# Kernel optimization log

Measured on AMD Instinct MI355X. Metric: run time of the kernel, lower is better.

Reference implementation:

```python
"""One inference step (DEPTH layers) of a hybrid chunk-causal streaming encoder.

Each layer is a single sandwich-normalised mixer sub-layer with two parallel
branches fed by ONE combined input projection of the pre-normed input:
  A) differential attention (8 heads, two softmax maps per head, learned lambda,
     per-head RMSNorm, T5 relative-position bias shared by all layers,
     block-causal chunk mask with CHUNK=64), times a SiLU gate path;
  B) short gated convolution  B * conv3(C * h), causal depthwise width-3 conv,
     times a SiLU gate path.
Each branch is projected to D_MODEL, the two are merged by per-channel sigmoid
gates computed from the input, then one output projection; the post-norm of
that is added to the residual.

Inputs:
  x_prompt   (BATCH, SEQ, D_MODEL)          first chunks of new streams, positions 0..SEQ-1
  x_sample   (DEC_BATCH, DEC_SEQ, D_MODEL)  next frames of running streams, positions PAST_LEN..
  cache_k    (DEPTH, DEC_BATCH, PAST_LEN, N_HEADS, 2*D_QK)  cached [k1|k2] rows
  cache_v    (DEPTH, DEC_BATCH, PAST_LEN, N_HEADS, D_V)     cached value rows
  state_conv (DEPTH, DEC_BATCH, CONV_K-1, CONV_W)           last 2 conv input rows
  + weights.
Output tuple:
  (y_prompt      (BATCH, SEQ, D_MODEL),
   y_sample      (DEC_BATCH, DEC_SEQ, D_MODEL),
   new_k_prompt  (DEPTH, BATCH, SEQ, N_HEADS, 2*D_QK),
   new_v_prompt  (DEPTH, BATCH, SEQ, N_HEADS, D_V),
   new_conv_prompt (DEPTH, BATCH, CONV_K-1, CONV_W),
   new_k_sample  (DEPTH, DEC_BATCH, DEC_SEQ, N_HEADS, 2*D_QK),
   new_v_sample  (DEPTH, DEC_BATCH, DEC_SEQ, N_HEADS, D_V),
   new_conv_sample (DEPTH, DEC_BATCH, CONV_K-1, CONV_W))
"""
import math
import jax, jax.numpy as jnp
from jax import lax
import numpy as np

D_MODEL = 2048
BATCH = 4
SEQ = 2048
DEPTH = 1
DEC_BATCH = 32
DEC_SEQ = 16
PAST_LEN = 2048

CHUNK = 64
N_HEADS = 8
D_QK = 64
D_V = 2 * D_QK
ATT_W = N_HEADS * D_V
CONV_W = D_MODEL // 2
CONV_K = 3
NUM_BUCKETS = 32
MAX_DISTANCE = 128
Q_BLOCK = 128
EPS = 1e-6
SPLIT_SIZES = (N_HEADS * 2 * D_QK,
               N_HEADS * 2 * D_QK,
               ATT_W,
               ATT_W,
               CONV_W,
               CONV_W,
               CONV_W,
               CONV_W,
               D_MODEL,
               D_MODEL)
N_IN = sum(SPLIT_SIZES)
SPLIT_IDX = tuple(int(i) for i in np.cumsum(SPLIT_SIZES)[:-1])


def rmsnorm(x, g):
    xf = x.astype(jnp.float32)
    xf = xf * lax.rsqrt(jnp.mean(xf * xf, axis=-1, keepdims=True) + EPS)
    return xf.astype(x.dtype) * g


def rel_bucket(rel):
    """T5 bidirectional bucketing of rel = key_pos - query_pos."""
    half = NUM_BUCKETS // 2
    max_exact = half // 2
    ret = (rel > 0).astype(jnp.int32) * half
    n = jnp.abs(rel)
    nf = jnp.maximum(n, 1).astype(jnp.float32)
    large = max_exact + (jnp.log(nf / max_exact) / math.log(MAX_DISTANCE / max_exact)
                         * (half - max_exact)).astype(jnp.int32)
    large = jnp.minimum(large, half - 1)
    return ret + jnp.where(n < max_exact, n, large)


def diff_attend(q, k, v, qpos, kpos, lam, rel_bias):
    """q (B,Tq,H,2*D_QK), k (B,Tk,H,2*D_QK), v (B,Tk,H,D_V) -> (B,Tq,H,D_V)."""
    bias = rel_bias[rel_bucket(kpos[None, :] - qpos[:, None])]
    bias = jnp.transpose(bias, (2, 0, 1)).astype(jnp.float32)
    mask = (kpos[None, :] // CHUNK) <= (qpos[:, None] // CHUNK)
    scale = 1.0 / math.sqrt(D_QK)

    def probs(qa, ka):
        s = jnp.einsum('bqhd,bkhd->bhqk', qa, ka).astype(jnp.float32) * scale + bias
        s = jnp.where(mask, s, jnp.finfo(jnp.float32).min)
        return jax.nn.softmax(s, axis=-1)

    a = probs(q[..., :D_QK], k[..., :D_QK]) - lam * probs(q[..., D_QK:], k[..., D_QK:])
    return jnp.einsum('bhqk,bkhe->bqhe', a.astype(v.dtype), v)


def attend_prompt(q, k, v, lam, rel_bias):
    """Sweep 128-query blocks over the full prompt (no history)."""
    b, t = q.shape[0], q.shape[1]
    nb = t // Q_BLOCK
    qb = q.reshape(b, nb, Q_BLOCK, N_HEADS, 2 * D_QK).transpose(1, 0, 2, 3, 4)
    starts = jnp.arange(nb, dtype=jnp.int32) * Q_BLOCK
    kpos = jnp.arange(t, dtype=jnp.int32)

    def blk(args):
        qi, s0 = args
        qpos = s0 + jnp.arange(Q_BLOCK, dtype=jnp.int32)
        return diff_attend(qi, k, v, qpos, kpos, lam, rel_bias)

    o = lax.map(blk, (qb, starts))
    return o.transpose(1, 0, 2, 3, 4).reshape(b, t, N_HEADS, D_V)


def short_conv(u, state, w):
    """Causal depthwise width-3 conv. u (B,T,C), state (B,K-1,C), w (K,C)."""
    t = u.shape[1]
    p = jnp.concatenate([state, u], axis=1)
    y = w[0] * p[:, 0:t] + w[1] * p[:, 1:t + 1] + w[2] * p[:, 2:t + 2]
    return y, p[:, -(CONV_K - 1):]


def mixer_layer(x, past_k, past_v, conv_state, is_prompt, lam, lam_init,
                norm_pre, norm_post, w_in, head_norm, conv_w,
                w_proj_attn, w_proj_conv, w_out, rel_bias):
    b, t, _ = x.shape
    xn = rmsnorm(x, norm_pre)
    p = jnp.einsum('btd,dn->btn', xn, w_in)
    q, k, v, za, bg, cg, h, zc, ga, gc = jnp.split(p, SPLIT_IDX, axis=-1)
    q = q.reshape(b, t, N_HEADS, 2 * D_QK)
    k = k.reshape(b, t, N_HEADS, 2 * D_QK)
    v = v.reshape(b, t, N_HEADS, D_V)
    if is_prompt:
        o = attend_prompt(q, k, v, lam, rel_bias)
    else:
        k_all = jnp.concatenate([past_k, k], axis=1)
        v_all = jnp.concatenate([past_v, v], axis=1)
        past = past_k.shape[1]
        qpos = past + jnp.arange(t, dtype=jnp.int32)
        kpos = jnp.arange(past + t, dtype=jnp.int32)
        o = diff_attend(q, k_all, v_all, qpos, kpos, lam, rel_bias)
    o = rmsnorm(o, head_norm) * (1.0 - lam_init)
    ya = jnp.einsum('bte,ed->btd', o.reshape(b, t, ATT_W) * jax.nn.silu(za), w_proj_attn)
    yc, new_conv = short_conv(cg * h, conv_state, conv_w)
    yc = jnp.einsum('btc,cd->btd', bg * yc * jax.nn.silu(zc), w_proj_conv)
    y = jnp.einsum('btd,de->bte', jax.nn.sigmoid(ga) * ya + jax.nn.sigmoid(gc) * yc, w_out)
    return x + rmsnorm(y, norm_post), k, v, new_conv


def setup_inputs(seed: int = 0) -> dict:
    key = jax.random.key(seed)
    ks = jax.random.split(key, 20)
    f32 = jnp.float32
    nrm = lambda k, s, sc: jax.random.normal(k, s, f32) * sc
    return {
        "x_prompt": nrm(ks[0], (BATCH, SEQ, D_MODEL), 1.0),
        "x_sample": nrm(ks[1], (DEC_BATCH, DEC_SEQ, D_MODEL), 1.0),
        "cache_k": nrm(ks[2], (DEPTH, DEC_BATCH, PAST_LEN, N_HEADS, 2 * D_QK), 1.0),
        "cache_v": nrm(ks[3], (DEPTH, DEC_BATCH, PAST_LEN, N_HEADS, D_V), 1.0),
        "state_conv": nrm(ks[4], (DEPTH, DEC_BATCH, CONV_K - 1, CONV_W), 1.0),
        "norm_pre": 1.0 + nrm(ks[5], (DEPTH, D_MODEL), 0.02),
        "norm_post": 1.0 + nrm(ks[6], (DEPTH, D_MODEL), 0.02),
        "w_in": nrm(ks[7], (DEPTH, D_MODEL, N_IN), D_MODEL ** -0.5),
        "lambda_q1": nrm(ks[8], (DEPTH, D_QK), 0.1),
        "lambda_k1": nrm(ks[9], (DEPTH, D_QK), 0.1),
        "lambda_q2": nrm(ks[10], (DEPTH, D_QK), 0.1),
        "lambda_k2": nrm(ks[11], (DEPTH, D_QK), 0.1),
        "head_norm": 1.0 + nrm(ks[12], (DEPTH, D_V), 0.02),
        "conv_w": nrm(ks[13], (DEPTH, CONV_K, CONV_W), CONV_K ** -0.5),
        "w_proj_attn": nrm(ks[14], (DEPTH, ATT_W, D_MODEL), ATT_W ** -0.5),
        "w_proj_conv": nrm(ks[15], (DEPTH, CONV_W, D_MODEL), CONV_W ** -0.5),
        "w_out": nrm(ks[16], (DEPTH, D_MODEL, D_MODEL), D_MODEL ** -0.5),
        "rel_bias": nrm(ks[17], (NUM_BUCKETS, N_HEADS), 0.5),
    }


def reference(x_prompt, x_sample, cache_k, cache_v, state_conv, norm_pre, norm_post,
              w_in, lambda_q1, lambda_k1, lambda_q2, lambda_k2, head_norm, conv_w,
              w_proj_attn, w_proj_conv, w_out, rel_bias):
    xp, xs = x_prompt, x_sample
    kp_l, vp_l, cp_l, ks_l, vs_l, cs_l = [], [], [], [], [], []
    zero_conv = jnp.zeros((xp.shape[0], CONV_K - 1, CONV_W), xp.dtype)
    for l in range(DEPTH):
        lam_init = 0.8 - 0.6 * math.exp(-0.3 * l)
        lam = (jnp.exp(jnp.sum(lambda_q1[l].astype(jnp.float32) * lambda_k1[l].astype(jnp.float32)))
               - jnp.exp(jnp.sum(lambda_q2[l].astype(jnp.float32) * lambda_k2[l].astype(jnp.float32)))
               + lam_init)
        weights = (norm_pre[l], norm_post[l], w_in[l], head_norm[l], conv_w[l],
                   w_proj_attn[l], w_proj_conv[l], w_out[l], rel_bias)
        xp, kp, vp, cp = mixer_layer(xp, None, None, zero_conv, True, lam, lam_init, *weights)
        xs, ksm, vsm, csm = mixer_layer(xs, cache_k[l], cache_v[l], state_conv[l], False,
                                        lam, lam_init, *weights)
        kp_l.append(kp); vp_l.append(vp); cp_l.append(cp)
        ks_l.append(ksm); vs_l.append(vsm); cs_l.append(csm)
    new_k_prompt = jnp.stack(kp_l, axis=0)
    new_v_prompt = jnp.stack(vp_l, axis=0)
    new_conv_prompt = jnp.stack(cp_l, axis=0)
    new_k_sample = jnp.stack(ks_l, axis=0)
    new_v_sample = jnp.stack(vs_l, axis=0)
    new_conv_sample = jnp.stack(cs_l, axis=0)
    return (xp, xs, new_k_prompt, new_v_prompt, new_conv_prompt,
            new_k_sample, new_v_sample, new_conv_sample)
```

## Files before the change

### kernel.hip

```cpp
#include <hip/hip_runtime.h>
#include <cstdio>
#include <cstdint>

#ifndef MK_N_LAUNCHES
#define MK_N_LAUNCHES 1
#endif
#define PROBE_LO -1
#define PROBE_HI -1
#define PROBE_MODE 0

constexpr int D_MODEL = 2048, BATCH = 4, SEQ = 2048, DEC_BATCH = 32, DEC_SEQ = 16, PAST = 2048, NH = 8, DQK = 64, DV = 128, ATT_W = 1024, CONV_W = 1024, N_IN = 12288;
constexpr int MP = BATCH * SEQ, MS = DEC_BATCH * DEC_SEQ, M = MP + MS;
constexpr float EPS = 1e-6f, LOG2E = 1.4426950408889634f, QSCALE = 0.125f * LOG2E, LAM_INIT = 0.2f;
constexpr size_t O_YP = 0, O_YS = O_YP + (size_t)MP * D_MODEL, O_KP = O_YS + (size_t)MS * D_MODEL, O_VP = O_KP + (size_t)MP * 1024, O_CP = O_VP + (size_t)MP * 1024,
                 O_KS = O_CP + (size_t)BATCH * 2 * CONV_W, O_VS = O_KS + (size_t)MS * 1024, O_CS = O_VS + (size_t)MS * 1024, O_END = O_CS + (size_t)DEC_BATCH * 2 * CONV_W;

constexpr size_t MiB = 1u << 20;
constexpr size_t WS_CTL = 0, CTL_ZERO_BYTES = 1 * MiB;
constexpr size_t WS_W1T = 2 * MiB, WS_W3T = 50 * MiB, WS_W4T = 58 * MiB, WS_XN = 66 * MiB, WS_QB = 100 * MiB, WS_KB = 117 * MiB, WS_VB = 134 * MiB,
                 WS_A3 = 151 * MiB, WS_U = 185 * MiB, WS_RB = 202 * MiB, WS_S2 = 236 * MiB, WS_MB = 270 * MiB, WS_Y = 304 * MiB, WS_END = 372 * MiB;
constexpr int CW_TMO = 0, CW_BAR = 4096;

constexpr int RING_BYTES = 131072, LDSCTL_OFF = RING_BYTES, MISC_OFF = LDSCTL_OFF + 320, TAB_OFF = LDSCTL_OFF + 512, HN_OFF = TAB_OFF + 1024, LDS_BYTES = 147456;
constexpr int NWAVES = 8;

#define GAS __attribute__((address_space(1)))
#define LAS __attribute__((address_space(3)))
typedef unsigned short bf16_t;
typedef short bf16x8 __attribute__((ext_vector_type(8)));
typedef short s16x4 __attribute__((ext_vector_type(4)));
typedef float f32x4 __attribute__((ext_vector_type(4)));
typedef float f32x16 __attribute__((ext_vector_type(16)));
typedef unsigned u32x4 __attribute__((ext_vector_type(4)));
typedef unsigned u32x2 __attribute__((ext_vector_type(2)));
typedef float f32x2_t __attribute__((ext_vector_type(2)));
typedef __bf16 bf16x2_t __attribute__((ext_vector_type(2)));
typedef GAS unsigned gu32;
#define RLX_AGENT __ATOMIC_RELAXED, __HIP_MEMORY_SCOPE_AGENT
#define LDS_WAIT() asm volatile("s_waitcnt lgkmcnt(0)" ::: "memory")
#define VM_WAIT() asm volatile("s_waitcnt vmcnt(0)" ::: "memory")

__device__ __forceinline__ unsigned pk_bf16(float lo, float hi) { f32x2_t v = {lo, hi}; bf16x2_t b = __builtin_convertvector(v, bf16x2_t); return __builtin_bit_cast(unsigned, b); }
__device__ __forceinline__ float bf_lo(unsigned w) { return __uint_as_float(w << 16); }
__device__ __forceinline__ float bf_hi(unsigned w) { return __uint_as_float(w & 0xffff0000u); }
__device__ __forceinline__ float fast_exp2(float x) { return __builtin_amdgcn_exp2f(x); }
__device__ __forceinline__ float fast_rcp(float x) { return __builtin_amdgcn_rcpf(x); }
__device__ __forceinline__ float sigmoidf_(float x) { x = fminf(fmaxf(x, -30.f), 30.f); return fast_rcp(1.f + fast_exp2(-x * LOG2E)); }
__device__ __forceinline__ float siluf_(float x) { return x * sigmoidf_(x); }

__host__ __device__ __forceinline__ int orig_col(int v) {
    if (v < 4096) return v;
    const int vl = v & 255;
    if (v < 8192) { const int j = (v - 4096) >> 8, bj = vl >> 7, wc = (vl >> 5) & 3, fq = (vl >> 3) & 3, n = (vl >> 2) & 1, e = vl & 3; return 4096 + 1024 * (2 * bj + n) + 64 * j + 16 * wc + 4 * fq + e; }
    const int j = (v - 8192) >> 8, bj = vl >> 7; return 8192 + 2048 * bj + 128 * j + (vl & 127);
}

namespace pg8 {
#define PG8_LAS __attribute__((address_space(3)))
constexpr int BM = 256, BK = 64, HALF = 128, HTB = HALF * BK * 2, STAGE_BYTES = 8 * HTB, NXCD = 8, WGM = 8;
__host__ __device__ __forceinline__ int lds_byte(int r, int c) { const int st = (r >> 4) * 2 + (c >> 5), rr = r & 15, cc = c & 31, ob = rr * 64 + cc * 2; return st * 1024 + (ob ^ (((ob >> 9) & 1) << 5)); }
__host__ __device__ __forceinline__ void stage_rc(int b, int& R, int& C) { const int st = b / 1024, sb = b % 1024, swz = sb ^ (((sb >> 9) & 1) << 5); R = (st >> 1) * 16 + swz / 64; C = (st & 1) * 32 + (swz % 64) / 2; }
__host__ __device__ __forceinline__ int perm32(int rho) { const int n = rho >> 4, i = rho & 15; return 8 * (i >> 2) + 4 * n + (i & 3); }
struct Unit { int pm, pn; };
struct Gemm { const bf16_t* A; const bf16_t* Bt; int M, N, K; };
struct StaticOrder {
    int nM, nN, nwg, G, c, limit;
    __host__ __device__ void init(int M_, int N_, int G_, int c_) { nM = M_ / BM; nN = N_ / BM; nwg = nM * nN; G = G_; c = c_; limit = nwg; }
    __host__ __device__ void unit_of(int L, Unit& u) const {
        int wgid = L; { const int q = nwg / NXCD, r = nwg % NXCD, xcd = wgid % NXCD, off = wgid / NXCD; wgid = (xcd < r ? xcd * (q + 1) : r * (q + 1) + (xcd - r) * q) + off; }
        const int nig = WGM * nN, gid = wgid / nig, fm = gid * WGM, gsz = (nM - fm) < WGM ? (nM - fm) : WGM;
        u.pm = fm + ((wgid % nig) % gsz); u.pn = (wgid % nig) / gsz;
    }
    __host__ __device__ bool next(int i, Unit& u) const {
        const long L = (long)i * G + c; if (L >= limit) return false;
        int wgid = (int)L; { const int q = nwg / NXCD, r = nwg % NXCD, xcd = wgid % NXCD, off = wgid / NXCD; wgid = (xcd < r ? xcd * (q + 1) : r * (q + 1) + (xcd - r) * q) + off; }
        const int nig = WGM * nN, gid = wgid / nig, fm = gid * WGM, gsz = (nM - fm) < WGM ? (nM - fm) : WGM;
        u.pm = fm + ((wgid % nig) % gsz); u.pn = (wgid % nig) / gsz; return true;
    }
    __device__ __forceinline__ void a_ready(const Unit&) const {}
    __device__ __forceinline__ void done(const Unit&) const {}
};

struct Epi1 {
    static constexpr bool PERM = true, AFTER_DRAIN = false, HAS_MID = false; static constexpr int MID_T = 0;
    bf16_t *Qb, *Kb, *Vb, *A3, *U, *R, *S2; float* out;
    __device__ __forceinline__ void mid(f32x4 (&)[2][2][4][2], const Unit&, int, int, int, int) const {}
    __device__ __forceinline__ void operator()(const f32x4 (&acc)[2][2][4][2], const Unit& u, int wr, int wc, int fr, int fq) const {
        const int row0 = u.pm * BM + wr * 64 + fr, pn = u.pn, cl = wc * 32 + 8 * fq;
        if (pn < 4) {
#pragma unroll
            for (int ai = 0; ai < 2; ++ai)
#pragma unroll
                for (int m = 0; m < 4; ++m) { bf16_t* rp = Qb + (size_t)(row0 + ai * HALF + m * 16) * 1024 + pn * 256 + cl;
#pragma unroll
                    for (int bj = 0; bj < 2; ++bj) { const f32x4 v0 = acc[ai][bj][m][0] * QSCALE, v1 = acc[ai][bj][m][1] * QSCALE;
                        u32x4 w; w.x = pk_bf16(v0[0], v0[1]); w.y = pk_bf16(v0[2], v0[3]); w.z = pk_bf16(v1[0], v1[1]); w.w = pk_bf16(v1[2], v1[3]); *(u32x4*)(rp + bj * HALF) = w; } }
        } else if (pn < 12) {
            const bool isk = pn < 8; const int ct = (isk ? pn - 4 : pn - 8) * 256 + cl;
            bf16_t* B = isk ? Kb : Vb;
            float* O = (u.pm < MP / BM) ? out + (isk ? O_KP : O_VP) : out + (isk ? O_KS : O_VS) - (size_t)MP * 1024;
#pragma unroll
            for (int ai = 0; ai < 2; ++ai)
#pragma unroll
                for (int m = 0; m < 4; ++m) { const size_t ro = (size_t)(row0 + ai * HALF + m * 16) * 1024 + ct;
#pragma unroll
                    for (int bj = 0; bj < 2; ++bj) { const f32x4 v0 = acc[ai][bj][m][0], v1 = acc[ai][bj][m][1];
                        *(f32x4*)(O + ro + bj * HALF) = v0; *(f32x4*)(O + ro + bj * HALF + 4) = v1;
                        u32x4 w; w.x = pk_bf16(v0[0], v0[1]); w.y = pk_bf16(v0[2], v0[3]); w.z = pk_bf16(v1[0], v1[1]); w.w = pk_bf16(v1[2], v1[3]); *(u32x4*)(B + ro + bj * HALF) = w; } }
        } else if (pn < 16) {
#pragma unroll
            for (int ai = 0; ai < 2; ++ai)
#pragma unroll
                for (int m = 0; m < 4; ++m) { bf16_t* rp = A3 + (size_t)(row0 + ai * HALF + m * 16) * 2048 + (pn - 12) * 256 + cl;
#pragma unroll
                    for (int bj = 0; bj < 2; ++bj) { const f32x4 a = acc[ai][bj][m][0], b = acc[ai][bj][m][1];
                        u32x4 w; w.x = pk_bf16(siluf_(a[0]), siluf_(a[1])); w.y = pk_bf16(siluf_(a[2]), siluf_(a[3])); w.z = pk_bf16(siluf_(b[0]), siluf_(b[1])); w.w = pk_bf16(siluf_(b[2]), siluf_(b[3]));
                        *(u32x4*)(rp + bj * HALF) = w; } }
        } else if (pn < 32) {
            const int ch0 = (pn - 16) * 64 + wc * 16 + 4 * fq;
#pragma unroll
            for (int ai = 0; ai < 2; ++ai)
#pragma unroll
                for (int m = 0; m < 4; ++m) { const size_t row = (size_t)(row0 + ai * HALF + m * 16);
                    const f32x4 bg = acc[ai][0][m][0], cg = acc[ai][0][m][1], hh = acc[ai][1][m][0], zc = acc[ai][1][m][1];
                    const f32x4 uu = cg * hh; u32x2 wu; wu.x = pk_bf16(uu[0], uu[1]); wu.y = pk_bf16(uu[2], uu[3]); *(u32x2*)(U + row * 1024 + ch0) = wu;
                    u32x2 wg; wg.x = pk_bf16(bg[0] * siluf_(zc[0]), bg[1] * siluf_(zc[1])); wg.y = pk_bf16(bg[2] * siluf_(zc[2]), bg[3] * siluf_(zc[3])); *(u32x2*)(A3 + row * 2048 + 1024 + ch0) = wg; }
        } else {
            const int ch0 = (pn - 32) * 128 + cl;
#pragma unroll
            for (int ai = 0; ai < 2; ++ai)
#pragma unroll
                for (int m = 0; m < 4; ++m) { const size_t ro = (size_t)(row0 + ai * HALF + m * 16) * 2048 + ch0; float rr[8], ss[8];
#pragma unroll
                    for (int n = 0; n < 2; ++n)
#pragma unroll
                        for (int e = 0; e < 4; ++e) { const float ga = fminf(fmaxf(acc[ai][0][m][n][e], -30.f), 30.f), gc = fminf(fmaxf(acc[ai][1][m][n][e], -30.f), 30.f);
                            const float ea = 1.f + fast_exp2(-ga * LOG2E), ec = 1.f + fast_exp2(-gc * LOG2E); rr[4 * n + e] = ec * fast_rcp(ea); ss[4 * n + e] = fast_rcp(ec); }
                    u32x4 w; w.x = pk_bf16(rr[0], rr[1]); w.y = pk_bf16(rr[2], rr[3]); w.z = pk_bf16(rr[4], rr[5]); w.w = pk_bf16(rr[6], rr[7]); *(u32x4*)(R + ro) = w;
                    u32x4 s; s.x = pk_bf16(ss[0], ss[1]); s.y = pk_bf16(ss[2], ss[3]); s.z = pk_bf16(ss[4], ss[5]); s.w = pk_bf16(ss[6], ss[7]); *(u32x4*)(S2 + ro) = s; }
        }
    }
};
struct Epi3 {
    static constexpr bool PERM = true, AFTER_DRAIN = false, HAS_MID = true; static constexpr int MID_T = 16;
    const bf16_t *R, *S2; bf16_t* Mb;
    __device__ __forceinline__ void mid(f32x4 (&acc)[2][2][4][2], const Unit& u, int wr, int wc, int fr_, int fq_) const {
        int fr = fr_, fq = fq_; asm volatile("" : "+v"(fr), "+v"(fq));
        const bf16_t* base = R + (size_t)(u.pm * BM + wr * 64 + fr) * 2048 + (u.pn * BM + wc * 32 + 8 * fq);
#pragma unroll
        for (int ai = 0; ai < 2; ++ai)
#pragma unroll
            for (int mp = 0; mp < 2; ++mp) {
#pragma unroll
                for (int mm = 0; mm < 2; ++mm) { const int m = 2 * mp + mm; const bf16_t* rp = base + (size_t)(ai * HALF + m * 16) * 2048;
#pragma unroll
                    for (int bj = 0; bj < 2; ++bj) { const u32x4 w = *(const u32x4*)(rp + bj * HALF);
                        acc[ai][bj][m][0] *= (f32x4){bf_lo(w.x), bf_hi(w.x), bf_lo(w.y), bf_hi(w.y)}; acc[ai][bj][m][1] *= (f32x4){bf_lo(w.z), bf_hi(w.z), bf_lo(w.w), bf_hi(w.w)}; } }
                asm volatile("" ::: "memory"); }
    }
    __device__ __forceinline__ void operator()(const f32x4 (&acc)[2][2][4][2], const Unit& u, int wr, int wc, int fr_, int fq_) const {
        int fr = fr_, fq = fq_; asm volatile("" : "+v"(fr), "+v"(fq));
        const size_t ro0 = (size_t)(u.pm * BM + wr * 64 + fr) * 2048 + (u.pn * BM + wc * 32 + 8 * fq);
#pragma unroll
        for (int ai = 0; ai < 2; ++ai)
#pragma unroll
            for (int mp = 0; mp < 2; ++mp) {
#pragma unroll
                for (int mm = 0; mm < 2; ++mm) { const int m = 2 * mp + mm; const size_t ro = ro0 + (size_t)(ai * HALF + m * 16) * 2048;
#pragma unroll
                    for (int bj = 0; bj < 2; ++bj) { const u32x4 s = *(const u32x4*)(S2 + ro + bj * HALF); const f32x4 a = acc[ai][bj][m][0], b = acc[ai][bj][m][1];
                        u32x4 w; w.x = pk_bf16(a[0] * bf_lo(s.x), a[1] * bf_hi(s.x)); w.y = pk_bf16(a[2] * bf_lo(s.y), a[3] * bf_hi(s.y)); w.z = pk_bf16(b[0] * bf_lo(s.z), b[1] * bf_hi(s.z)); w.w = pk_bf16(b[2] * bf_lo(s.w), b[3] * bf_hi(s.w));
                        *(u32x4*)(Mb + ro + bj * HALF) = w; } }
                asm volatile("" ::: "memory"); }
    }
    __device__ __forceinline__ void tail_mid(f32x4 (&acc)[2], int row, int col) const {
#pragma unroll
        for (int n = 0; n < 2; ++n) { const u32x2 r = *(const u32x2*)(R + (size_t)row * 2048 + col + 16 * n); acc[n] *= (f32x4){bf_lo(r.x), bf_hi(r.x), bf_lo(r.y), bf_hi(r.y)}; }
    }
    __device__ __forceinline__ void tail_out(const f32x4 (&acc)[2], int row, int col) const {
#pragma unroll
        for (int n = 0; n < 2; ++n) { const size_t ro = (size_t)row * 2048 + col + 16 * n; const u32x2 t = *(const u32x2*)(S2 + ro);
            u32x2 w; w.x = pk_bf16(acc[n][0] * bf_lo(t.x), acc[n][1] * bf_hi(t.x)); w.y = pk_bf16(acc[n][2] * bf_lo(t.y), acc[n][3] * bf_hi(t.y)); *(u32x2*)(Mb + ro) = w; }
    }
};
struct EpiY {
    static constexpr bool PERM = true, AFTER_DRAIN = false, HAS_MID = false; static constexpr int MID_T = 0;
    bf16_t* Y;
    __device__ __forceinline__ void mid(f32x4 (&)[2][2][4][2], const Unit&, int, int, int, int) const {}
    __device__ __forceinline__ void operator()(const f32x4 (&acc)[2][2][4][2], const Unit& u, int wr, int wc, int fr, int fq) const {
        const int row0 = u.pm * BM + wr * 64 + fr, col0 = u.pn * BM + wc * 32 + 8 * fq;
#pragma unroll
        for (int ai = 0; ai < 2; ++ai)
#pragma unroll
            for (int m = 0; m < 4; ++m) { bf16_t* rp = Y + (size_t)(row0 + ai * HALF + m * 16) * 2048 + col0;
#pragma unroll
                for (int bj = 0; bj < 2; ++bj) { const f32x4 a = acc[ai][bj][m][0], b = acc[ai][bj][m][1];
                    u32x4 w; w.x = pk_bf16(a[0], a[1]); w.y = pk_bf16(a[2], a[3]); w.z = pk_bf16(b[0], b[1]); w.w = pk_bf16(b[2], b[3]); *(u32x4*)(rp + bj * HALF) = w; } }
    }
    __device__ __forceinline__ void tail_mid(f32x4 (&)[2], int, int) const {}
    __device__ __forceinline__ void tail_out(const f32x4 (&acc)[2], int row, int col) const {
#pragma unroll
        for (int n = 0; n < 2; ++n) { u32x2 w; w.x = pk_bf16(acc[n][0], acc[n][1]); w.y = pk_bf16(acc[n][2], acc[n][3]); *(u32x2*)(Y + (size_t)row * 2048 + col + 16 * n) = w; }
    }
};

template <class Epi, class Sched, bool ALIGN_EPI = false, bool SP2 = false>
__device__ __forceinline__ void gemm_phase(PG8_LAS unsigned char* lds, const Gemm g, const Sched& S, const Epi& E) {
    const int tid = threadIdx.x, wid = __builtin_amdgcn_readfirstlane(tid >> 6), lane = tid & 63, wr = wid >> 2, wc = wid & 3, fr = lane & 15, fq = lane >> 4;
    const int K = g.K, nt = K / BK;
    unsigned voffA[2], voffB[2];
#pragma unroll
    for (int i = 0; i < 2; ++i) { int R, C; stage_rc(tid * 16 + i * 8192, R, C); const int Rb = Epi::PERM ? ((R & ~31) + perm32(R & 31)) : R;
        voffA[i] = (unsigned)(R * K + C) * 2u; voffB[i] = (unsigned)(Rb * K + C) * 2u; }
    const size_t kstep = (size_t)(BK * 2);
    const size_t hstep = (size_t)HALF * K * 2;
    const size_t tstep = 2 * hstep;
    const unsigned ldsw = (unsigned)wid * 1024u;
    const int aoff = lds_byte(wr * 64 + fr, fq * 8), boff = lds_byte(wc * 32 + fr, fq * 8);
#define PG8_SA(b, h) (((b) * 2 + (h)) * HTB)
#define PG8_SB(b, h) ((4 + (b) * 2 + (h)) * HTB)
#define PG8_STAGE(bufoff, gbase, voff) do { _Pragma("unroll") for (int _i = 0; _i < 2; ++_i) \
        __builtin_amdgcn_global_load_lds((const unsigned*)((const char*)(gbase) + (voff)[_i]), (PG8_LAS unsigned*)(lds + (bufoff) + ldsw + _i * 8192), 16, 0, 0); } while (0)
#define PG8_LDA(dst, b, h) do { _Pragma("unroll") for (int m = 0; m < 4; ++m) _Pragma("unroll") for (int k = 0; k < 2; ++k) dst[m][k] = *(const PG8_LAS bf16x8*)(lds + PG8_SA(b, h) + aoff + m * 2048 + k * 1024); } while (0)
#define PG8_LDB(dst, b, h) do { _Pragma("unroll") for (int n = 0; n < 2; ++n) _Pragma("unroll") for (int k = 0; k < 2; ++k) dst[n][k] = *(const PG8_LAS bf16x8*)(lds + PG8_SB(b, h) + boff + n * 2048 + k * 1024); } while (0)
#define PG8_MMA(ai, bj, At, Bt) do { __builtin_amdgcn_s_setprio(1); _Pragma("unroll") for (int m = 0; m < 4; ++m) _Pragma("unroll") for (int n = 0; n < 2; ++n) _Pragma("unroll") for (int k = 0; k < 2; ++k) \
        acc[ai][bj][m][n] = __builtin_amdgcn_mfma_f32_16x16x32_bf16(Bt[n][k], At[m][k], acc[ai][bj][m][n], 0, 0, 0); __builtin_amdgcn_s_setprio(0); } while (0)
#define PG8_WAIT_V(n) asm volatile("s_waitcnt vmcnt(" #n ")" ::: "memory")
#define PG8_WAIT_L(n) asm volatile("s_waitcnt lgkmcnt(" #n ")" ::: "memory")
#define PG8_BAR __builtin_amdgcn_s_barrier()
#define PG8_SCHED __builtin_amdgcn_sched_barrier(0)
    Unit cur, nxt; int ui = 0;
    if (!S.next(0, cur)) return;
    f32x4 acc[2][2][4][2];
#pragma unroll
    for (int a = 0; a < 2; ++a)
#pragma unroll
        for (int b = 0; b < 2; ++b)
#pragma unroll
            for (int m = 0; m < 4; ++m)
#pragma unroll
                for (int n = 0; n < 2; ++n) acc[a][b][m][n] = (f32x4){0.f, 0.f, 0.f, 0.f};
    bf16x8 At[4][2], B0[2][2], B1[2][2];
    const char* cA = (const char*)g.A + (size_t)cur.pm * tstep; const char* cB = (const char*)g.Bt + (size_t)cur.pn * tstep;
    S.a_ready(cur);
    if constexpr (SP2) {
        PG8_STAGE(PG8_SB(0, 0), cB, voffB); PG8_STAGE(PG8_SB(0, 1), cB + hstep, voffB); PG8_STAGE(PG8_SA(0, 0), cA, voffA); PG8_STAGE(PG8_SA(0, 1), cA + hstep, voffA);
        if (wr == 1) PG8_BAR;
        PG8_WAIT_V(2); PG8_BAR;
        PG8_STAGE(PG8_SB(1, 0), cB + kstep, voffB); PG8_STAGE(PG8_SA(1, 0), cA + kstep, voffA); PG8_STAGE(PG8_SB(1, 1), cB + hstep + kstep, voffB);
        PG8_WAIT_V(6); PG8_BAR;
    } else {
        PG8_STAGE(PG8_SB(0, 0), cB, voffB); PG8_STAGE(PG8_SA(0, 0), cA, voffA); PG8_STAGE(PG8_SB(0, 1), cB + hstep, voffB); PG8_STAGE(PG8_SA(0, 1), cA + hstep, voffA);
        if (wr == 1) PG8_BAR;
        PG8_WAIT_V(4); PG8_BAR;
        PG8_STAGE(PG8_SB(1, 0), cB + kstep, voffB); PG8_STAGE(PG8_SA(1, 0), cA + kstep, voffA); PG8_STAGE(PG8_SB(1, 1), cB + hstep + kstep, voffB);
        PG8_WAIT_V(6); PG8_BAR;
// ... 475 lines not shown
    __syncthreads();
    for (int t = 0; t < NTC; t += 2) {
        SAMPLE_TILE(t);
        store_tile_f32(R1, lds + L_K + TILEB, lds + L_V + TILEB, tid);
        if (t + 3 < NTC) load_tile_f32(R1, ck, cv, (t + 3) * 64, h, tid);
        __syncthreads();
        SAMPLE_TILE(t + 1);
        if (t + 2 < NTC) { store_tile_f32(R0, lds + L_K, lds + L_V, tid); if (t + 4 < NTC) load_tile_f32(R0, ck, cv, (t + 4) * 64, h, tid); }
        else { TileRegs RN; load_tile_bf16(RN, F.KB(), F.VB(), rowq, h, tid, DEC_SEQ); store_tile_bf16(RN, lds + L_K, lds + L_V, tid); }
        __syncthreads();
    }
    SAMPLE_TILE(NTC);
    __syncthreads();
#undef SAMPLE_TILE
    l += __shfl_xor(l, 32);
    const float inv = 1.f / l;
    LAS float* stg = (LAS float*)(lds + L_K);
    if (r32 < 16) {
#pragma unroll
        for (int g = 0; g < 4; ++g) { const f32x4 v = {o[0][4 * g] * inv, o[0][4 * g + 1] * inv, o[0][4 * g + 2] * inv, o[0][4 * g + 3] * inv};
            *(LAS f32x4*)(stg + (map * 16 + r32) * 128 + 32 * c + 8 * g + 4 * hi) = v; }
    }
    __syncthreads();
    {
        const int q = tid >> 5, d4 = (tid & 31) * 4;
        const f32x4 s1 = *(LAS const f32x4*)(stg + q * 128 + d4), s2 = *(LAS const f32x4*)(stg + (16 + q) * 128 + d4);
        f32x4 v = s1 - s2 * lam; float ssq = (v.x * v.x + v.y * v.y) + (v.z * v.z + v.w * v.w);
#pragma unroll
        for (int x = 1; x < 32; x <<= 1) ssq += __shfl_xor(ssq, x);
        const float rs = 1.f / sqrtf(ssq * (1.f / DV) + EPS); const f32x4 hv = *(LAS const f32x4*)(hn + d4);
        bf16_t* ap = F.A3() + (rowq + q) * 2048 + h * 128 + d4; const u32x2 z = *(const u32x2*)ap;
        u32x2 w; w.x = pk_bf16(v.x * rs * hv.x * bf_lo(z.x), v.y * rs * hv.y * bf_hi(z.x)); w.y = pk_bf16(v.z * rs * hv.z * bf_lo(z.y), v.w * rs * hv.w * bf_hi(z.y));
        *(u32x2*)ap = w;
    }
    __syncthreads();
}
#undef MFMA32
}

__device__ __forceinline__ void unpack8(const u32x4 w, float (&f)[8]) { f[0] = bf_lo(w.x); f[1] = bf_hi(w.x); f[2] = bf_lo(w.y); f[3] = bf_hi(w.y); f[4] = bf_lo(w.z); f[5] = bf_hi(w.z); f[6] = bf_lo(w.w); f[7] = bf_hi(w.w); }
__device__ __forceinline__ void conv_phase(Frame& F, int widx, int nwg) {
    const int NTH = nwg * NWAVES * 64; const int gt = widx * (NWAVES * 64) + F.tid;
    const bf16_t* U = F.U(); bf16_t* A3 = F.A3();
    for (int it = gt; it < (M / 8) * 128; it += NTH) {
        const int row0 = (it >> 7) * 8, c8 = (it & 127) * 8;
        int t0, T; const float* st = nullptr; float* oc;
        if (row0 < MP) { t0 = row0 & (SEQ - 1); T = SEQ; oc = F.out + O_CP + (size_t)(row0 >> 11) * 2 * CONV_W; }
        else { const int sr = row0 - MP; t0 = sr & (DEC_SEQ - 1); T = DEC_SEQ; st = F.sconv + (size_t)(sr >> 4) * 2 * CONV_W; oc = F.out + O_CS + (size_t)(sr >> 4) * 2 * CONV_W; }
        u32x4 uw[10], gw[8];
#pragma unroll
        for (int i = 0; i < 8; ++i) { uw[i + 2] = *(const u32x4*)(U + (size_t)(row0 + i) * 1024 + c8); gw[i] = *(const u32x4*)(A3 + (size_t)(row0 + i) * 2048 + 1024 + c8); }
        float um2[8], um1[8];
        if (t0 >= 2) { uw[0] = *(const u32x4*)(U + (size_t)(row0 - 2) * 1024 + c8); uw[1] = *(const u32x4*)(U + (size_t)(row0 - 1) * 1024 + c8); unpack8(uw[0], um2); unpack8(uw[1], um1); }
        else if (st) { const f32x4 a = *(const f32x4*)(st + c8), b = *(const f32x4*)(st + c8 + 4), c = *(const f32x4*)(st + CONV_W + c8), d = *(const f32x4*)(st + CONV_W + c8 + 4);
            um2[0] = a.x; um2[1] = a.y; um2[2] = a.z; um2[3] = a.w; um2[4] = b.x; um2[5] = b.y; um2[6] = b.z; um2[7] = b.w; um1[0] = c.x; um1[1] = c.y; um1[2] = c.z; um1[3] = c.w; um1[4] = d.x; um1[5] = d.y; um1[6] = d.z; um1[7] = d.w; }
        else {
#pragma unroll
            for (int e = 0; e < 8; ++e) { um2[e] = 0.f; um1[e] = 0.f; } }
        float w0[8], w1[8], w2[8];
        { const f32x4 a = *(const f32x4*)(F.convw + c8), b = *(const f32x4*)(F.convw + c8 + 4); w0[0] = a.x; w0[1] = a.y; w0[2] = a.z; w0[3] = a.w; w0[4] = b.x; w0[5] = b.y; w0[6] = b.z; w0[7] = b.w; }
        { const f32x4 a = *(const f32x4*)(F.convw + CONV_W + c8), b = *(const f32x4*)(F.convw + CONV_W + c8 + 4); w1[0] = a.x; w1[1] = a.y; w1[2] = a.z; w1[3] = a.w; w1[4] = b.x; w1[5] = b.y; w1[6] = b.z; w1[7] = b.w; }
        { const f32x4 a = *(const f32x4*)(F.convw + 2 * CONV_W + c8), b = *(const f32x4*)(F.convw + 2 * CONV_W + c8 + 4); w2[0] = a.x; w2[1] = a.y; w2[2] = a.z; w2[3] = a.w; w2[4] = b.x; w2[5] = b.y; w2[6] = b.z; w2[7] = b.w; }
#pragma unroll
        for (int i = 0; i < 8; ++i) {
            float uc[8], gg[8], y[8]; unpack8(uw[i + 2], uc); unpack8(gw[i], gg);
#pragma unroll
            for (int e = 0; e < 8; ++e) y[e] = gg[e] * (w0[e] * um2[e] + w1[e] * um1[e] + w2[e] * uc[e]);
            u32x4 w; w.x = pk_bf16(y[0], y[1]); w.y = pk_bf16(y[2], y[3]); w.z = pk_bf16(y[4], y[5]); w.w = pk_bf16(y[6], y[7]); *(u32x4*)(A3 + (size_t)(row0 + i) * 2048 + 1024 + c8) = w;
            const int t = t0 + i;
            if (t >= T - 2) { float* op = oc + (size_t)(t - (T - 2)) * CONV_W + c8; *(f32x4*)op = (f32x4){uc[0], uc[1], uc[2], uc[3]}; *(f32x4*)(op + 4) = (f32x4){uc[4], uc[5], uc[6], uc[7]}; }
#pragma unroll
            for (int e = 0; e < 8; ++e) { um2[e] = um1[e]; um1[e] = uc[e]; }
        }
    }
}
__device__ __forceinline__ void p2_attention(Frame& F) {
    float s1 = 0.f, s2 = 0.f;
    for (int i = 0; i < DQK; ++i) { s1 += F.lq1[i] * F.lk1[i]; s2 += F.lq2[i] * F.lk2[i]; }
    const float lam = expf(s1) - expf(s2) + LAM_INIT;
    if (F.tid < DV) ((LAS float*)(F.lds + HN_OFF))[F.tid] = F.hnorm[F.tid] * (1.f - LAM_INIT);
    __syncthreads();
    if (F.G == 256) {
        const int bx = blockIdx.x, idx = bx >> 3, gi = (bx & 7) * 16 + (idx >> 1);
        const int bh = gi >> 2, sq = gi & 3;
        if ((idx & 1) == 0) {
            if (F.mode == 0 || F.mode == 1) for (int i = 0; i < 2; ++i) att::sample_unit(F, gi >> 2, (2 * gi + i) & 7, lam);
            if (F.mode == 0 || F.mode == 1) att::prompt_unit(F, bh >> 3, bh & 7, 1 + sq, lam);
        } else {
            if (F.mode == 0 || F.mode == 2 || F.mode == 3) conv_phase(F, gi, 128);
            if (F.mode == 0 || F.mode == 2) for (int i = 0; i < 3; ++i) {
                const int qb = (i == 0) ? ((sq == 3) ? 11 : 15 - sq) : (i == 1) ? ((sq == 0) ? 12 : (sq == 1) ? 8 : (sq == 2) ? 9 : 10) : ((sq == 0) ? 0 : 4 + sq);
                att::prompt_unit(F, bh >> 3, bh & 7, qb, lam); }
        }
    } else {
        conv_phase(F, F.vcu, F.G);
        for (int u = F.vcu; u < DEC_BATCH * NH; u += F.G) att::sample_unit(F, u >> 3, u & 7, lam);
        for (int u = F.vcu; u < BATCH * NH * 16; u += F.G) { const int bh = u >> 4, sq = u & 15; att::prompt_unit(F, bh >> 3, bh & 7, sq, lam); }
    }
}
__device__ __forceinline__ void p5_post(Frame& F) {
    const int gw = F.vcu * NWAVES + F.wave, NGW = F.G * NWAVES;
    for (int m = gw; m < M; m += NGW) {
        const GAS u32x4* yr = (const GAS u32x4*)(F.Y() + (size_t)m * D_MODEL) + F.lane;
        const float* xrow = (m < MP) ? F.xp + (size_t)m * D_MODEL : F.xs + (size_t)(m - MP) * D_MODEL;
        float* orow = (m < MP) ? F.out + O_YP + (size_t)m * D_MODEL : F.out + O_YS + (size_t)(m - MP) * D_MODEL;
        u32x4 yw[4]; f32x4 xv[4][2]; float s = 0.f;
#pragma unroll
        for (int j = 0; j < 4; ++j) { yw[j] = yr[64 * j]; const GAS f32x4* xr = (const GAS f32x4*)(xrow + 512 * j + 8 * F.lane); xv[j][0] = xr[0]; xv[j][1] = xr[1]; }
        float y[4][8];
#pragma unroll
        for (int j = 0; j < 4; ++j) { y[j][0] = bf_lo(yw[j].x); y[j][1] = bf_hi(yw[j].x); y[j][2] = bf_lo(yw[j].y); y[j][3] = bf_hi(yw[j].y); y[j][4] = bf_lo(yw[j].z); y[j][5] = bf_hi(yw[j].z); y[j][6] = bf_lo(yw[j].w); y[j][7] = bf_hi(yw[j].w);
#pragma unroll
            for (int e = 0; e < 8; ++e) s += y[j][e] * y[j][e]; }
        const float rs = 1.f / sqrtf(wave_sum(s) * (1.f / D_MODEL) + EPS);
#pragma unroll
        for (int j = 0; j < 4; ++j) { const GAS f32x4* gr = (const GAS f32x4*)(F.npost + 512 * j + 8 * F.lane); const f32x4 g0 = gr[0], g1 = gr[1];
            GAS f32x4* op = (GAS f32x4*)(orow + 512 * j + 8 * F.lane);
            op[0] = xv[j][0] + (f32x4){y[j][0], y[j][1], y[j][2], y[j][3]} * rs * g0; op[1] = xv[j][1] + (f32x4){y[j][4], y[j][5], y[j][6], y[j][7]} * rs * g1; }
    }
}

constexpr int N_LAUNCHES = MK_N_LAUNCHES, PER_PHASE = 6;
struct Args { const float* in[18]; float* out; unsigned char* ws; int ph_lo, ph_hi, li, pad; };
__global__ void __launch_bounds__(NWAVES * 64, 2) mk_fwd(Args args) {
    extern __shared__ __attribute__((aligned(16))) unsigned char lds[];
    Frame F;
    F.lds = (LAS unsigned char*)lds;
    F.MISC = (volatile LAS unsigned*)(F.lds + MISC_OFF);
    F.tid = threadIdx.x; F.lane = F.tid & 63; F.wave = __builtin_amdgcn_readfirstlane(F.tid >> 6);
    F.mode = args.pad; F.G = gridDim.x; { const int bx = blockIdx.x; F.vcu = (F.G % 8 == 0) ? (bx % 8) * (F.G / 8) + bx / 8 : bx; }
    unsigned char* ws = args.ws;
    F.ctl = (gu32*)(ws + WS_CTL);
    F.xp = args.in[0]; F.xs = args.in[1]; F.ck = args.in[2]; F.cv = args.in[3]; F.sconv = args.in[4]; F.npre = args.in[5]; F.npost = args.in[6]; F.w_in = args.in[7];
    F.lq1 = args.in[8]; F.lk1 = args.in[9]; F.lq2 = args.in[10]; F.lk2 = args.in[11]; F.hnorm = args.in[12]; F.convw = args.in[13]; F.wpa = args.in[14]; F.wpc = args.in[15];
    F.wout = args.in[16]; F.relb = args.in[17]; F.out = args.out;
    F.ws = ws;
    for (int u = F.tid; u < 512 / 4; u += NWAVES * 64) ((LAS unsigned*)(F.lds + LDSCTL_OFF))[u] = 0u;
    __syncthreads();
    XcdBarrier bar; bar.bar = (unsigned*)(F.ctl + CW_BAR); bar.x = 0; bar.st = nullptr;
    if (N_LAUNCHES != PER_PHASE) bar = xcd_barrier_post((unsigned*)(F.ctl + CW_BAR) + args.li * XCD_BAR_WORDS, F.MISC + 8);
#define GRID_BAR() do { if (N_LAUNCHES != PER_PHASE) xcd_barrier(bar); } while (0)
    const int lo = args.ph_lo, hi = args.ph_hi;
#ifndef PH_MASK
#define PH_MASK 63
#endif
#define IN(k) (((PH_MASK >> (k)) & 1) && lo <= (k) && (k) < hi)
#define BOTH(k) (IN(k) && IN((k) + 1))
    if (IN(0)) { p0_prologue(F); if (BOTH(0)) GRID_BAR(); }
    if (IN(1)) {
        pg8::Gemm g{F.XN(), F.W1T(), M, N_IN, D_MODEL}; pg8::StaticOrder S; S.init(M, N_IN, F.G, (int)blockIdx.x);
        pg8::Epi1 E{F.QB(), F.KB(), F.VB(), F.A3(), F.U(), F.RB(), F.S2(), F.out};
        pg8::gemm_phase<pg8::Epi1, pg8::StaticOrder, true, true>(F.lds, g, S, E);
        if (BOTH(1)) GRID_BAR();
    }
    if (IN(2)) { p2_attention(F); if (BOTH(2)) GRID_BAR(); }
    if (IN(3)) {
        pg8::Gemm g{F.A3(), F.W3T(), M, D_MODEL, D_MODEL}; pg8::StaticOrder S; S.init(M, D_MODEL, F.G, (int)blockIdx.x);
        pg8::Epi3 E{F.RB(), F.S2(), F.MB()};
        S.limit = (S.nwg / F.G) * F.G;
        pg8::gemm_phase<pg8::Epi3, pg8::StaticOrder, true, true>(F.lds, g, S, E);
        if (F.mode != 4) pg8::gemm_tail<pg8::Epi3>(F.lds, g, S, E);
        if (BOTH(3)) GRID_BAR();
    }
    if (IN(4)) {
        pg8::Gemm g{F.MB(), F.W4T(), M, D_MODEL, D_MODEL}; pg8::StaticOrder S; S.init(M, D_MODEL, F.G, (int)blockIdx.x);
        pg8::EpiY E{F.Y()};
        S.limit = (S.nwg / F.G) * F.G;
        pg8::gemm_phase<pg8::EpiY, pg8::StaticOrder, true, true>(F.lds, g, S, E);
        if (F.mode != 4) pg8::gemm_tail<pg8::EpiY>(F.lds, g, S, E);
        if (BOTH(4)) GRID_BAR();
    }
    if (IN(5)) { p5_post(F); }
#undef IN
#undef BOTH
}
// ... 26 lines not shown
```

Before: 809.1 us.

## Rebalance attention work across CTAs, batch epilogue loads, shrink control zeroing

Three changes at once. The prompt attention query blocks are now handled entirely by the conv-side CTAs, four per unit in a mirrored pairing (15-sq, 8+sq, 7-sq, sq), while the sample-side CTAs only run decode attention. The GEMM epilogues (Epi3 mid and output) now issue all R and S2 row loads up front before the multiplies, so the loads overlap instead of being serialized behind compiler barriers. The control-region zeroing shrinks from 1 MiB to 64 KiB. The rebalance changes critical-path length per CTA and may leave the sample CTAs idle, and the batched loads raise register pressure.

```diff
diff --git a/kernel.hip b/kernel.hip
--- a/kernel.hip
+++ b/kernel.hip
@@ -16,7 +16,7 @@
                  O_KS = O_CP + (size_t)BATCH * 2 * CONV_W, O_VS = O_KS + (size_t)MS * 1024, O_CS = O_VS + (size_t)MS * 1024, O_END = O_CS + (size_t)DEC_BATCH * 2 * CONV_W;
 
 constexpr size_t MiB = 1u << 20;
-constexpr size_t WS_CTL = 0, CTL_ZERO_BYTES = 1 * MiB;
+constexpr size_t WS_CTL = 0, CTL_ZERO_BYTES = 64 * 1024;
 constexpr size_t WS_W1T = 2 * MiB, WS_W3T = 50 * MiB, WS_W4T = 58 * MiB, WS_XN = 66 * MiB, WS_QB = 100 * MiB, WS_KB = 117 * MiB, WS_VB = 134 * MiB,
                  WS_A3 = 151 * MiB, WS_U = 185 * MiB, WS_RB = 202 * MiB, WS_S2 = 236 * MiB, WS_MB = 270 * MiB, WS_Y = 304 * MiB, WS_END = 372 * MiB;
 constexpr int CW_TMO = 0, CW_BAR = 4096;
@@ -147,31 +147,38 @@
     __device__ __forceinline__ void mid(f32x4 (&acc)[2][2][4][2], const Unit& u, int wr, int wc, int fr_, int fq_) const {
         int fr = fr_, fq = fq_; asm volatile("" : "+v"(fr), "+v"(fq));
         const bf16_t* base = R + (size_t)(u.pm * BM + wr * 64 + fr) * 2048 + (u.pn * BM + wc * 32 + 8 * fq);
+        u32x4 w[2][4][2];
 #pragma unroll
         for (int ai = 0; ai < 2; ++ai)
 #pragma unroll
-            for (int mp = 0; mp < 2; ++mp) {
-#pragma unroll
-                for (int mm = 0; mm < 2; ++mm) { const int m = 2 * mp + mm; const bf16_t* rp = base + (size_t)(ai * HALF + m * 16) * 2048;
-#pragma unroll
-                    for (int bj = 0; bj < 2; ++bj) { const u32x4 w = *(const u32x4*)(rp + bj * HALF);
-                        acc[ai][bj][m][0] *= (f32x4){bf_lo(w.x), bf_hi(w.x), bf_lo(w.y), bf_hi(w.y)}; acc[ai][bj][m][1] *= (f32x4){bf_lo(w.z), bf_hi(w.z), bf_lo(w.w), bf_hi(w.w)}; } }
-                asm volatile("" ::: "memory"); }
+            for (int m = 0; m < 4; ++m)
+#pragma unroll
+                for (int bj = 0; bj < 2; ++bj) w[ai][m][bj] = *(const u32x4*)(base + (size_t)(ai * HALF + m * 16) * 2048 + bj * HALF);
+#pragma unroll
+        for (int ai = 0; ai < 2; ++ai)
+#pragma unroll
+            for (int m = 0; m < 4; ++m)
+#pragma unroll
+                for (int bj = 0; bj < 2; ++bj) { const u32x4 x = w[ai][m][bj];
+                    acc[ai][bj][m][0] *= (f32x4){bf_lo(x.x), bf_hi(x.x), bf_lo(x.y), bf_hi(x.y)}; acc[ai][bj][m][1] *= (f32x4){bf_lo(x.z), bf_hi(x.z), bf_lo(x.w), bf_hi(x.w)}; }
     }
     __device__ __forceinline__ void operator()(const f32x4 (&acc)[2][2][4][2], const Unit& u, int wr, int wc, int fr_, int fq_) const {
         int fr = fr_, fq = fq_; asm volatile("" : "+v"(fr), "+v"(fq));
         const size_t ro0 = (size_t)(u.pm * BM + wr * 64 + fr) * 2048 + (u.pn * BM + wc * 32 + 8 * fq);
 #pragma unroll
-        for (int ai = 0; ai < 2; ++ai)
-#pragma unroll
-            for (int mp = 0; mp < 2; ++mp) {
-#pragma unroll
-                for (int mm = 0; mm < 2; ++mm) { const int m = 2 * mp + mm; const size_t ro = ro0 + (size_t)(ai * HALF + m * 16) * 2048;
-#pragma unroll
-                    for (int bj = 0; bj < 2; ++bj) { const u32x4 s = *(const u32x4*)(S2 + ro + bj * HALF); const f32x4 a = acc[ai][bj][m][0], b = acc[ai][bj][m][1];
-                        u32x4 w; w.x = pk_bf16(a[0] * bf_lo(s.x), a[1] * bf_hi(s.x)); w.y = pk_bf16(a[2] * bf_lo(s.y), a[3] * bf_hi(s.y)); w.z = pk_bf16(b[0] * bf_lo(s.z), b[1] * bf_hi(s.z)); w.w = pk_bf16(b[2] * bf_lo(s.w), b[3] * bf_hi(s.w));
-                        *(u32x4*)(Mb + ro + bj * HALF) = w; } }
-                asm volatile("" ::: "memory"); }
+        for (int ai = 0; ai < 2; ++ai) {
+            u32x4 sv[4][2];
+#pragma unroll
+            for (int m = 0; m < 4; ++m)
+#pragma unroll
+                for (int bj = 0; bj < 2; ++bj) sv[m][bj] = *(const u32x4*)(S2 + ro0 + (size_t)(ai * HALF + m * 16) * 2048 + bj * HALF);
+#pragma unroll
+            for (int m = 0; m < 4; ++m) { const size_t ro = ro0 + (size_t)(ai * HALF + m * 16) * 2048;
+#pragma unroll
+                for (int bj = 0; bj < 2; ++bj) { const u32x4 s = sv[m][bj]; const f32x4 a = acc[ai][bj][m][0], b = acc[ai][bj][m][1];
+                    u32x4 w; w.x = pk_bf16(a[0] * bf_lo(s.x), a[1] * bf_hi(s.x)); w.y = pk_bf16(a[2] * bf_lo(s.y), a[3] * bf_hi(s.y)); w.z = pk_bf16(b[0] * bf_lo(s.z), b[1] * bf_hi(s.z)); w.w = pk_bf16(b[2] * bf_lo(s.w), b[3] * bf_hi(s.w));
+                    *(u32x4*)(Mb + ro + bj * HALF) = w; } }
+            asm volatile("" ::: "memory"); }
     }
     __device__ __forceinline__ void tail_mid(f32x4 (&acc)[2], int row, int col) const {
 #pragma unroll
@@ -813,15 +820,12 @@
     __syncthreads();
     if (F.G == 256) {
         const int bx = blockIdx.x, idx = bx >> 3, gi = (bx & 7) * 16 + (idx >> 1);
-        const int bh = gi >> 2, sq = gi & 3;
         if ((idx & 1) == 0) {
             if (F.mode == 0 || F.mode == 1) for (int i = 0; i < 2; ++i) att::sample_unit(F, gi >> 2, (2 * gi + i) & 7, lam);
-            if (F.mode == 0 || F.mode == 1) att::prompt_unit(F, bh >> 3, bh & 7, 1 + sq, lam);
         } else {
             if (F.mode == 0 || F.mode == 2 || F.mode == 3) conv_phase(F, gi, 128);
-            if (F.mode == 0 || F.mode == 2) for (int i = 0; i < 3; ++i) {
-                const int qb = (i == 0) ? ((sq == 3) ? 11 : 15 - sq) : (i == 1) ? ((sq == 0) ? 12 : (sq == 1) ? 8 : (sq == 2) ? 9 : 10) : ((sq == 0) ? 0 : 4 + sq);
-                att::prompt_unit(F, bh >> 3, bh & 7, qb, lam); }
+            const int bh = gi >> 2, sq = gi & 3;
+            if (F.mode == 0 || F.mode == 2) for (int i = 0; i < 4; ++i) { const int qb = (i == 0) ? 15 - sq : (i == 1) ? 8 + sq : (i == 2) ? 7 - sq : sq; att::prompt_unit(F, bh >> 3, bh & 7, qb, lam); }
         }
     } else {
         conv_phase(F, F.vcu, F.G);
```

After: 800.9 us. Within noise of the previous version (-1.0%).
